# Kernel optimization log

Hardware: AMD Instinct MI355X
Metric: run time of the kernel (lower is better)

## Reference

```python
"""Bidirectional hybrid encoder layer (Hymba-style parallel head groups).

Each layer: one RMSNorm feeds one combined input projection whose columns are
partitioned between two head groups: (A) differential attention with a shared
T5 relative-position bias, and (B) a bidirectional Griffin RG-LRU block (centred
width-4 depthwise conv, forward + backward RG-LRU scans with separate gate/decay
parameters, GeLU output gate). Group outputs are concatenated and passed through
one output projection and a residual add, followed by a pre-normed SwiGLU FFN
with its own residual add. A final RMSNorm closes the trunk.

Inputs:  x (BATCH, SEQ, D_MODEL) float32 plus parameters (see setup_inputs).
Output:  (BATCH, SEQ, D_MODEL).
"""
import math
import jax, jax.numpy as jnp
from jax import lax

D_MODEL = 1024
BATCH = 8
SEQ = 4096
DEPTH = 1

D_ATTN = D_MODEL // 2
D_LRU = D_MODEL - D_ATTN
DIFF_HEAD_DIM = 64
N_DIFF_HEADS = D_ATTN // (2 * DIFF_HEAD_DIM)
DIFF_V_DIM = 2 * DIFF_HEAD_DIM
Q_BLOCK = 128
NUM_BUCKETS = 32
MAX_DISTANCE = 128
LRU_BLOCKS = 8
LRU_BLOCK_DIM = D_LRU // LRU_BLOCKS
CONV_WIDTH = 4
LRU_C = 8.0
D_FF = int(math.ceil(D_MODEL * 8 / 3 / 256) * 256)
D_IN = 3 * D_ATTN + 2 * D_LRU
NORM_EPS = 1e-6


def rms_norm(x, g):
    xf = x.astype(jnp.float32)
    y = xf * lax.rsqrt(jnp.mean(xf * xf, axis=-1, keepdims=True) + NORM_EPS)
    return (y * g.astype(jnp.float32)).astype(x.dtype)


def t5_bucket(rel):
    """Bidirectional T5 bucket of relative distance rel = key_pos - query_pos."""
    half = NUM_BUCKETS // 2
    ret = jnp.where(rel > 0, half, 0)
    n = jnp.abs(rel)
    max_exact = half // 2
    nf = jnp.maximum(n, 1).astype(jnp.float32)
    large = max_exact + (jnp.log(nf / max_exact) / math.log(MAX_DISTANCE / max_exact)
                         * (half - max_exact)).astype(jnp.int32)
    large = jnp.minimum(large, half - 1)
    return ret + jnp.where(n < max_exact, n, large)


def diff_attention(q, k, v, lam, rel_bias, subln_g, lambda_init):
    """q,k: (B,S,D_ATTN) -> heads (H,2,d); v: (B,S,D_ATTN) -> (H,2d). Returns (B,S,D_ATTN)."""
    B, S, _ = q.shape
    H, Dh, Dv = N_DIFF_HEADS, DIFF_HEAD_DIM, DIFF_V_DIM
    nb = S // Q_BLOCK
    q = q.reshape(B, S, H, 2, Dh)
    k = k.reshape(B, S, H, 2, Dh)
    v = v.reshape(B, S, H, Dv).transpose(0, 2, 1, 3)
    k1 = k[:, :, :, 0].transpose(0, 2, 1, 3)
    k2 = k[:, :, :, 1].transpose(0, 2, 1, 3)
    q1b = q[:, :, :, 0].transpose(0, 2, 1, 3).reshape(B, H, nb, Q_BLOCK, Dh).transpose(2, 0, 1, 3, 4)
    q2b = q[:, :, :, 1].transpose(0, 2, 1, 3).reshape(B, H, nb, Q_BLOCK, Dh).transpose(2, 0, 1, 3, 4)
    starts = jnp.arange(nb, dtype=jnp.int32) * Q_BLOCK
    key_pos = jnp.arange(S, dtype=jnp.int32)
    scale = 1.0 / math.sqrt(Dh)
    table = rel_bias.astype(jnp.float32)

    def one_block(args):
        q1_blk, q2_blk, start = args
        q_pos = start + jnp.arange(Q_BLOCK, dtype=jnp.int32)
        bucket = t5_bucket(key_pos[None, :] - q_pos[:, None])
        bias = table[bucket].transpose(2, 0, 1)[None]
        s1 = jnp.einsum('bhqd,bhkd->bhqk', q1_blk, k1).astype(jnp.float32) * scale + bias
        s2 = jnp.einsum('bhqd,bhkd->bhqk', q2_blk, k2).astype(jnp.float32) * scale + bias
        attn = jax.nn.softmax(s1, axis=-1) - lam * jax.nn.softmax(s2, axis=-1)
        return jnp.einsum('bhqk,bhkd->bhqd', attn.astype(v.dtype), v)

    o = lax.map(one_block, (q1b, q2b, starts))
    o = o.transpose(1, 0, 3, 2, 4).reshape(B, S, H, Dv)
    o = rms_norm(o, subln_g) * (1.0 - lambda_init)
    return o.reshape(B, S, H * Dv)


def block_diag_linear(x, w, b):
    """x: (B,S,D_LRU); w: (LRU_BLOCKS, bd, bd); b: (D_LRU,)."""
    B, S, _ = x.shape
    xb = x.reshape(B, S, LRU_BLOCKS, LRU_BLOCK_DIM)
    return jnp.einsum('bsnd,nde->bsne', xb, w).reshape(B, S, D_LRU) + b


def centred_depthwise_conv(x, w, b):
    """Width-4 centred depthwise conv over positions (offsets -2..+1). w: (4, D_LRU)."""
    S = x.shape[1]
    xp = jnp.pad(x, ((0, 0), (CONV_WIDTH // 2, CONV_WIDTH - 1 - CONV_WIDTH // 2), (0, 0)))
    out = sum(xp[:, t:t + S] * w[t] for t in range(CONV_WIDTH))
    return out + b


def rglru_direction(xc, w_r, b_r, w_i, b_i, lam, reverse):
    """One RG-LRU scan over positions. xc: (B,S,D_LRU) float32."""
    r = jax.nn.sigmoid(block_diag_linear(xc, w_r, b_r))
    i = jax.nn.sigmoid(block_diag_linear(xc, w_i, b_i))
    log_a = -LRU_C * r * jax.nn.softplus(-lam)
    a = jnp.exp(log_a)
    u = jnp.sqrt(-jnp.expm1(2.0 * log_a)) * (i * xc)

    def combine(left, right):
        a1, b1 = left
        a2, b2 = right
        return a1 * a2, a2 * b1 + b2

    _, h = lax.associative_scan(combine, (a, u), reverse=reverse, axis=1)
    return h


def bidirectional_rglru_group(xr, gr, conv_w, conv_b, w_rg, b_rg, w_ig, b_ig, lru_lambda):
    xf = xr.astype(jnp.float32)
    xc = centred_depthwise_conv(xf, conv_w.astype(jnp.float32), conv_b.astype(jnp.float32))
    h_fwd = rglru_direction(xc, w_rg[0].astype(jnp.float32), b_rg[0].astype(jnp.float32),
                            w_ig[0].astype(jnp.float32), b_ig[0].astype(jnp.float32),
                            lru_lambda[0].astype(jnp.float32), reverse=False)
    h_bwd = rglru_direction(xc, w_rg[1].astype(jnp.float32), b_rg[1].astype(jnp.float32),
                            w_ig[1].astype(jnp.float32), b_ig[1].astype(jnp.float32),
                            lru_lambda[1].astype(jnp.float32), reverse=True)
    y = jax.nn.gelu(gr.astype(jnp.float32)) * (h_fwd + h_bwd)
    return y.astype(xr.dtype)


def setup_inputs(seed: int = 0) -> dict:
    key = jax.random.key(seed)
    ks = jax.random.split(key, 24)
    f32 = jnp.float32

    def nrm(k, shape, scale):
        return jax.random.normal(k, shape, f32) * scale

    def gain(k, shape):
        return 1.0 + 0.05 * jax.random.normal(k, shape, f32)

    u = jax.random.uniform(ks[13], (DEPTH, 2, D_LRU), f32, 0.9, 0.999)
    a0 = u ** (1.0 / LRU_C)
    lru_lambda = jnp.log(a0) - jnp.log1p(-a0)
    return {
        "x": jax.random.normal(ks[0], (BATCH, SEQ, D_MODEL), f32),
        "attn_norm_g": gain(ks[1], (DEPTH, D_MODEL)),
        "w_in": nrm(ks[2], (DEPTH, D_MODEL, D_IN), D_MODEL ** -0.5),
        "lambda_q1": nrm(ks[3], (DEPTH, DIFF_HEAD_DIM), 0.1),
        "lambda_k1": nrm(ks[4], (DEPTH, DIFF_HEAD_DIM), 0.1),
        "lambda_q2": nrm(ks[5], (DEPTH, DIFF_HEAD_DIM), 0.1),
        "lambda_k2": nrm(ks[6], (DEPTH, DIFF_HEAD_DIM), 0.1),
        "subln_g": gain(ks[7], (DEPTH, DIFF_V_DIM)),
        "rel_bias": nrm(ks[8], (NUM_BUCKETS, N_DIFF_HEADS), 0.5),
        "conv_w": nrm(ks[9], (DEPTH, CONV_WIDTH, D_LRU), CONV_WIDTH ** -0.5),
        "conv_b": nrm(ks[10], (DEPTH, D_LRU), 0.01),
        "w_rg": nrm(ks[11], (DEPTH, 2, LRU_BLOCKS, LRU_BLOCK_DIM, LRU_BLOCK_DIM), LRU_BLOCK_DIM ** -0.5),
        "b_rg": nrm(ks[12], (DEPTH, 2, D_LRU), 0.01),
        "w_ig": nrm(ks[14], (DEPTH, 2, LRU_BLOCKS, LRU_BLOCK_DIM, LRU_BLOCK_DIM), LRU_BLOCK_DIM ** -0.5),
        "b_ig": nrm(ks[15], (DEPTH, 2, D_LRU), 0.01),
        "lru_lambda": lru_lambda,
        "w_out": nrm(ks[16], (DEPTH, D_MODEL, D_MODEL), D_MODEL ** -0.5),
        "ffn_norm_g": gain(ks[17], (DEPTH, D_MODEL)),
        "w_gate": nrm(ks[18], (DEPTH, D_MODEL, D_FF), D_MODEL ** -0.5),
        "w_up": nrm(ks[19], (DEPTH, D_MODEL, D_FF), D_MODEL ** -0.5),
        "w_down": nrm(ks[20], (DEPTH, D_FF, D_MODEL), D_FF ** -0.5),
        "final_norm_g": gain(ks[21], (D_MODEL,)),
    }


def reference(x, attn_norm_g, w_in, lambda_q1, lambda_k1, lambda_q2, lambda_k2, subln_g,
              rel_bias, conv_w, conv_b, w_rg, b_rg, w_ig, b_ig, lru_lambda, w_out,
              ffn_norm_g, w_gate, w_up, w_down, final_norm_g):
    h = x
    for l in range(DEPTH):
        lambda_init = 0.8 - 0.6 * math.exp(-0.3 * l)
        n = rms_norm(h, attn_norm_g[l])
        proj = jnp.einsum('bsd,de->bse', n, w_in[l])
        q, k, v, xr, gr = jnp.split(
            proj, [D_ATTN, 2 * D_ATTN, 3 * D_ATTN, 3 * D_ATTN + D_LRU], axis=-1)
        lam = (jnp.exp(jnp.sum(lambda_q1[l].astype(jnp.float32) * lambda_k1[l].astype(jnp.float32)))
               - jnp.exp(jnp.sum(lambda_q2[l].astype(jnp.float32) * lambda_k2[l].astype(jnp.float32)))
               + lambda_init)
        y_attn = diff_attention(q, k, v, lam, rel_bias, subln_g[l], lambda_init)
        y_lru = bidirectional_rglru_group(xr, gr, conv_w[l], conv_b[l], w_rg[l], b_rg[l],
                                          w_ig[l], b_ig[l], lru_lambda[l])
        mixed = jnp.concatenate([y_attn, y_lru], axis=-1)
        h = h + jnp.einsum('bse,ed->bsd', mixed, w_out[l])
        n2 = rms_norm(h, ffn_norm_g[l])
        g = jnp.einsum('bsd,df->bsf', n2, w_gate[l])
        up = jnp.einsum('bsd,df->bsf', n2, w_up[l])
        h = h + jnp.einsum('bsf,fd->bsd', jax.nn.silu(g) * up, w_down[l])
    return rms_norm(h, final_norm_g)
```

## Files before the change

### kernel.hip

```cpp
#include <hip/hip_runtime.h>
#include <hip/hip_cooperative_groups.h>
#include <cstdio>
#include <cstdint>
#include <cmath>
#define STAGE 4
namespace pg8 {
#define PG8_LAS __attribute__((address_space(3)))
typedef unsigned short bf16_t;
typedef short bf16x8 __attribute__((ext_vector_type(8)));
typedef float f32x4 __attribute__((ext_vector_type(4)));
typedef unsigned u32x4 __attribute__((ext_vector_type(4)));
constexpr int BM = 256, BK = 64, HALF = 128, HTB = HALF * BK * 2  , STAGE_BYTES = 8 * HTB, NXCD = 8, WGM = 8;

__host__ __device__ __forceinline__ int lds_byte(int r, int c) { const int st = (r >> 4) * 2 + (c >> 5), rr = r & 15, cc = c & 31, ob = rr * 64 + cc * 2; return st * 1024 + (ob ^ (((ob >> 9) & 1) << 5)); }
__host__ __device__ __forceinline__ void stage_rc(int b, int& R, int& C) { const int st = b / 1024, sb = b % 1024, swz = sb ^ (((sb >> 9) & 1) << 5); R = (st >> 1) * 16 + swz / 64; C = (st & 1) * 32 + (swz % 64) / 2; }
__host__ __device__ __forceinline__ int perm32(int rho) { const int n = rho >> 4, i = rho & 15; return 8 * (i >> 2) + 4 * n + (i & 3); }

struct Unit { int pm, pn; };
struct Gemm { const bf16_t* A; const bf16_t* Bt; int M, N, K; };

struct StaticOrder {
    int nM, nN, nwg, G, c;
    __host__ __device__ void init(int M, int N, int G_, int c_) { nM = M / BM; nN = N / BM; nwg = nM * nN; G = G_; c = c_; }
    __host__ __device__ bool next(int i, Unit& u) const {
// ... 25 lines not shown
#pragma unroll
                for (int bj = 0; bj < 2; ++bj) {
                    f32x4 v0 = acc[ai][bj][m][0], v1 = acc[ai][bj][m][1];
                    const int cs = half * 256 + bj * HALF + wc * 32 + 8 * fq;
                    if (sec == 0) { v0 = v0 * qscale; v1 = v1 * qscale; *(u32x4*)(Q + (size_t)row * 512 + cs) = pack8(v0, v1); }
                    else if (sec == 1) { const int h = half * 2 + bj, s = wc >> 1, chunk = 4 * (wc & 1) + fq;
                        *(u32x4*)(KT + ((((size_t)(b * 4 + h) * 2 + s) * 64 + t) * 8 + chunk) * 512 + rr * 8) = pack8(v0, v1); }
                    else if (sec == 2) { const int h = half * 2 + bj;
                        *(u32x4*)(VT + (((size_t)(b * 4 + h) * 64 + t) * 4 + wc) * 2048 + rr * 32 + 8 * fq) = pack8(v0, v1); }
                    else if (sec == 3) { *(u32x4*)(XR + (size_t)row * 512 + cs) = pack8(v0, v1); }
                    else { *(u32x4*)(GR + (size_t)row * 512 + cs) = pack8(v0, v1); }
                }
            }
    }
};
template <bool WRITE_HB> struct EpiResid {
    static constexpr bool PERM = false, AFTER_DRAIN = false;
    const float* base; float* out; bf16_t* hb; float* rss; int ldc;
    __device__ __forceinline__ void operator()(const f32x4 (&acc)[2][2][4][2], const Unit& u, int wr, int wc, int fr, int fq) const {
        const int col0 = u.pn * BM + wc * 32 + 4 * fq;
#pragma unroll
        for (int ai = 0; ai < 2; ++ai)
#pragma unroll
            for (int m = 0; m < 4; ++m) {
                const int row = u.pm * BM + ai * HALF + wr * 64 + m * 16 + fr; const size_t off = (size_t)row * ldc + col0; float ss = 0.f;
#pragma unroll
                for (int bj = 0; bj < 2; ++bj)
#pragma unroll
                    for (int n = 0; n < 2; ++n) {
                        const f32x4 bs = *(const f32x4*)(base + off + bj * HALF + n * 16); const f32x4 o = acc[ai][bj][m][n] + bs;
                        *(f32x4*)(out + off + bj * HALF + n * 16) = o;
                        if (WRITE_HB) { u32x2 w; w.x = cvt_pk_bf16(o[0], o[1]); w.y = cvt_pk_bf16(o[2], o[3]); *(u32x2*)(hb + off + bj * HALF + n * 16) = w; }
                        ss += (o[0] * o[0] + o[1] * o[1]) + (o[2] * o[2] + o[3] * o[3]);
                    }
                ss += __shfl_xor(ss, 16); ss += __shfl_xor(ss, 32);
                if (fq == 0) rss[(size_t)row * 16 + u.pn * 4 + wc] = ss;
            }
    }
};
struct EpiGateUp {
    static constexpr bool PERM = true, AFTER_DRAIN = false;
    bf16_t* act; const float* rss; int ldo; float eps;
    __device__ __forceinline__ void operator()(const f32x4 (&acc)[2][2][4][2], const Unit& u, int wr, int wc, int fr, int fq) const {
        const int col0 = u.pn * HALF + wc * 32 + 8 * fq;
#pragma unroll
        for (int ai = 0; ai < 2; ++ai)
#pragma unroll
            for (int m = 0; m < 4; ++m) {
                const int row = u.pm * BM + ai * HALF + wr * 64 + m * 16 + fr;
                const f32x4* rp = (const f32x4*)(rss + (size_t)row * 16); const f32x4 s0 = rp[0], s1 = rp[1], s2 = rp[2], s3 = rp[3];
                const float tot = ((s0[0] + s0[1]) + (s0[2] + s0[3])) + ((s1[0] + s1[1]) + (s1[2] + s1[3])) + ((s2[0] + s2[1]) + (s2[2] + s2[3])) + ((s3[0] + s3[1]) + (s3[2] + s3[3]));
                const float rstd = __builtin_amdgcn_rsqf(tot * (1.0f / 1024.0f) + eps);
                f32x4 o[2];
#pragma unroll
                for (int n = 0; n < 2; ++n) {
                    const f32x4 g = acc[ai][0][m][n] * rstd, up = acc[ai][1][m][n] * rstd;
#pragma unroll
                    for (int i = 0; i < 4; ++i) { const float e = __builtin_amdgcn_exp2f(g[i] * -1.4426950408889634f); o[n][i] = g[i] * __builtin_amdgcn_rcpf(1.0f + e) * up[i]; }
                }
                *(u32x4*)(act + (size_t)row * ldo + col0) = pack8(o[0], o[1]);
            }
    }
};
template <class Epi, class Sched, bool ALIGN_EPI = false, bool SP2 = false>
__device__ __forceinline__ void gemm_phase(PG8_LAS unsigned char* lds, const Gemm g, const Sched& S, const Epi& E) {
    const int tid = threadIdx.x, wid = __builtin_amdgcn_readfirstlane(tid >> 6), lane = tid & 63, wr = wid >> 2, wc = wid & 3, fr = lane & 15, fq = lane >> 4;
    const int K = g.K, nt = K / BK;
    unsigned voffA[2], voffB[2];
#pragma unroll
    for (int i = 0; i < 2; ++i) { int R, C; stage_rc(tid * 16 + i * 8192, R, C); const int Rb = Epi::PERM ? ((R & ~31) + perm32(R & 31)) : R;
        voffA[i] = (unsigned)(R * K + C) * 2u; voffB[i] = (unsigned)(Rb * K + C) * 2u; }
    const size_t kstep = (size_t)(BK * 2);
    const size_t hstep = (size_t)HALF * K * 2;
    const size_t tstep = 2 * hstep;
    const unsigned ldsw = (unsigned)wid * 1024u;
// ... 193 lines not shown
static_assert(WS_ACT + (size_t)M * DFF * 2 <= WS_MIXED, "act overlays Q..HF only");
constexpr int RING_BYTES = 131072, LDS_MISC = 131072, LDS_BYTES = 147456;

__device__ __forceinline__ unsigned cvt_pk_bf16(float lo, float hi) { return pg8::cvt_pk_bf16(lo, hi); }
__device__ __forceinline__ float bf2f(unsigned short b) { return __uint_as_float(((unsigned)b) << 16); }
__device__ __forceinline__ float wave_sum(float v) {
#pragma unroll
    for (int o = 1; o < 64; o <<= 1) v += __shfl_xor(v, o);
    return v;
}
__device__ __forceinline__ float fast_sigmoid(float x) { return __builtin_amdgcn_rcpf(1.0f + __builtin_amdgcn_exp2f(-LOG2E * x)); }

template <int MAP  >
__device__ __forceinline__ void p0_transpose_item(const float* W, int K, int N, bf16_t* WT, const float* gk, LAS float* scr, int item, int lane) {
    const int nblk = N / 32, kb = item / nblk, nb = item % nblk, k0 = 64 * kb, n0 = 32 * nb;
#pragma unroll 8
    for (int i = 0; i < 32; ++i) { const int kk = 2 * i + (lane >> 5); float v = W[(size_t)(k0 + kk) * N + n0 + (lane & 31)]; if (gk) v *= gk[k0 + kk]; scr[kk * 33 + (lane & 31)] = v; }
    asm volatile("s_waitcnt lgkmcnt(0)" ::: "memory");
    const int c = lane & 7;
#pragma unroll
    for (int j = 0; j < 4; ++j) { const int n = (lane >> 3) + 8 * j; const LAS float* s = scr + (8 * c) * 33 + n;
        u32x4 o; o.x = cvt_pk_bf16(s[0 * 33], s[1 * 33]); o.y = cvt_pk_bf16(s[2 * 33], s[3 * 33]); o.z = cvt_pk_bf16(s[4 * 33], s[5 * 33]); o.w = cvt_pk_bf16(s[6 * 33], s[7 * 33]);
        const int f = n0 + n; const int drow = (MAP == 0) ? f : (256 * (f >> 7) + (f & 127) + (MAP == 2 ? 128 : 0));
        *(u32x4*)(WT + (size_t)drow * K + k0 + 8 * c) = o; }
    asm volatile("s_waitcnt lgkmcnt(0)" ::: "memory");
}
__device__ __forceinline__ void rms_row_to_bf16(const float* xrow, const float* g, bf16_t* orow, int lane) {
    const f32x4* xr = (const f32x4*)xrow + lane; const f32x4* gr = (const f32x4*)g + lane;
    f32x4 v[4]; float s = 0.f;
#pragma unroll
    for (int j = 0; j < 4; ++j) { v[j] = xr[64 * j]; s += (v[j][0] * v[j][0] + v[j][1] * v[j][1]) + (v[j][2] * v[j][2] + v[j][3] * v[j][3]); }
    const float rstd = 1.0f / sqrtf(wave_sum(s) * (1.f / D) + EPS);
    u32x2* o8 = (u32x2*)orow + lane;
#pragma unroll
    for (int j = 0; j < 4; ++j) { const f32x4 gg = gr[64 * j]; u32x2 w; w.x = cvt_pk_bf16(v[j][0] * rstd * gg[0], v[j][1] * rstd * gg[1]); w.y = cvt_pk_bf16(v[j][2] * rstd * gg[2], v[j][3] * rstd * gg[3]); o8[64 * j] = w; }
}

namespace att {
constexpr int NT = S / 64, SLOT = 16384, LDS_K = 0, LDS_V = 3 * SLOT, LDS_OST = 4 * SLOT, LDS_X = 0;
constexpr int LDS_WSF = LDS_MISC, LDS_BIAS = LDS_MISC + 2048, LDS_TOT = LDS_MISC + 3072, LDS_CW = LDS_MISC + 5120;
constexpr int THR = 8;
typedef LAS const char* lds_cptr;
typedef short v4i16_t __attribute__((ext_vector_type(4)));
__device__ __forceinline__ int crow(int r, int hi) { return (r & 3) + 8 * (r >> 2) + 4 * hi; }
__device__ __forceinline__ void glds16(const void* gsrc, unsigned lds_dst) { unsigned keep;
    asm volatile("s_mov_b32 %0, m0\n\ts_mov_b32 m0, %2\n\ts_nop 0\n\tglobal_load_lds_dwordx4 %1, off\n\ts_mov_b32 m0, %0" : "=&s"(keep) : "v"(gsrc), "s"(lds_dst) : "memory"); }
__device__ __forceinline__ s16x4 vtr(lds_cptr p) { return __builtin_bit_cast(s16x4, __builtin_amdgcn_ds_read_tr16_b64_v4i16((LAS v4i16_t*)p)); }
#define ATT_MX3(a, b, c) __builtin_fmaxf(__builtin_fmaxf((a), (b)), (c))
__device__ __forceinline__ float rowmax(const f32x16& p0, const f32x16& p1) {
    float a = ATT_MX3(p0[0], p0[1], p1[0]), b = ATT_MX3(p0[2], p0[3], p1[1]); a = ATT_MX3(a, p1[2], p1[3]);
// ... 143 lines not shown
        bf16_t* Ow = MIXED + (rowbase + qw0) * 1024 + h * 128;
#pragma unroll
        for (int i = 0; i < 8; ++i) { const int row = i * 4 + (lane >> 4), ch = lane & 15; const u32x4 v = *(const LAS u32x4*)(stg + row * 128 + ch * 8); *(u32x4*)(Ow + (size_t)row * 1024 + ch * 8) = v; }
    }
    asm volatile("s_waitcnt vmcnt(0) lgkmcnt(0)\n\ts_barrier" ::: "memory");
#undef ATT_DMA_TILE
#undef ATT_ROT
}
}

namespace lru {
template <int N> __device__ __forceinline__ float dpp_shr(float v, float ident) {
    return __int_as_float(__builtin_amdgcn_update_dpp(__float_as_int(ident), __float_as_int(v), 0x110 + N, 0xF, 0xF, false));
}
#define LRU_MFMA16(a, b, c) __builtin_amdgcn_mfma_f32_16x16x32_bf16(a, b, c, 0, 0, 0)
__device__ __forceinline__ void lru_item(int b, int cg, const bf16_t* XR, const bf16_t* GR, float* HF, bf16_t* MIXED, LAS unsigned char* lds,
                                         const float* conv_w, const float* conv_b, const float* w_rg, const float* b_rg, const float* w_ig, const float* b_ig, const float* lru_lambda) {
    const int tid = threadIdx.x, lane = tid & 63, p = lane & 15, g = lane >> 4; const int wid = __builtin_amdgcn_readfirstlane(tid >> 6);
    const int n = cg >> 2, e16 = cg & 3, c0 = n * 64 + e16 * 16;
    const size_t rowbase = (size_t)b * S;
    LAS float* tot = (LAS float*)(lds + att::LDS_TOT);
    bf16x8 idf;
#pragma unroll
    for (int j = 0; j < 8; ++j) idf[j] = ((8 * g + j) == (16 * (e16 & 1) + p)) ? (short)0x3f80 : (short)0;
    int par = 0;
    LAS float* cwl = (LAS float*)(lds + att::LDS_CW);
    if (tid < 320) { const int j = tid >> 6, c = tid & 63; cwl[tid] = (j < 4) ? conv_w[j * 512 + n * 64 + c] : conv_b[n * 64 + c]; }
    __syncthreads();
    for (int dir = 0; dir < 2; ++dir) {
        bf16x8 wrf[2], wif[2];
#pragma unroll
        for (int ks = 0; ks < 2; ++ks) {
            unsigned wr_[4], wi_[4];
#pragma unroll
            for (int j2 = 0; j2 < 4; ++j2) { const int d = 32 * ks + 8 * g + 2 * j2; const size_t i0 = ((size_t)((dir * 8 + n) * 64 + d)) * 64 + e16 * 16 + p;
                wr_[j2] = cvt_pk_bf16(w_rg[i0], w_rg[i0 + 64]); wi_[j2] = cvt_pk_bf16(w_ig[i0], w_ig[i0 + 64]); }
            wrf[ks] = __builtin_bit_cast(bf16x8, (u32x4){wr_[0], wr_[1], wr_[2], wr_[3]}); wif[ks] = __builtin_bit_cast(bf16x8, (u32x4){wi_[0], wi_[1], wi_[2], wi_[3]});
        }
        float br[4], bi[4], sp8[4], carry[4];
#pragma unroll
        for (int r = 0; r < 4; ++r) { const int c = dir * 512 + c0 + 4 * g + r; br[r] = b_rg[c]; bi[r] = b_ig[c]; const float lm = lru_lambda[c]; sp8[r] = 8.0f * log1pf(expf(-lm)); carry[r] = 0.f; }
        for (int sc = 0; sc < 8; ++sc) {
            const int P0 = sc * 512 + wid * 64;
            f32x4 ar[4], ai[4], ax[4];
            {
                const int Pb = P0 + 4 * p; const int tlo = dir ? (S - 1 - Pb - 5) : (Pb - 2);
                bf16x8 xf[4][2];
#pragma unroll
                for (int ks = 0; ks < 2; ++ks) {
                    const int c8 = n * 64 + 32 * ks + 8 * g, cl8 = 32 * ks + 8 * g;
                    bf16x8 rowv[7];
#pragma unroll
                    for (int k = 0; k < 7; ++k) {
                        const int tt = tlo + k; const bool ok = (tt >= 0) && (tt < S); const int tc = tt < 0 ? 0 : (tt >= S ? S - 1 : tt);
                        const bf16x8 xv = *(const bf16x8*)(XR + (rowbase + tc) * 512 + c8);
                        rowv[k] = ok ? xv : (bf16x8){0, 0, 0, 0, 0, 0, 0, 0};
                    }
                    float wj[4][8], bb[8];
#pragma unroll
                    for (int j = 0; j < 4; ++j) { const f32x4 w0 = *(const LAS f32x4*)(cwl + j * 64 + cl8), w1 = *(const LAS f32x4*)(cwl + j * 64 + cl8 + 4);
#pragma unroll
                        for (int e = 0; e < 4; ++e) { wj[j][e] = w0[e]; wj[j][4 + e] = w1[e]; } }
                    { const f32x4 b0 = *(const LAS f32x4*)(cwl + 256 + cl8), b1 = *(const LAS f32x4*)(cwl + 256 + cl8 + 4);
#pragma unroll
                      for (int e = 0; e < 4; ++e) { bb[e] = b0[e]; bb[4 + e] = b1[e]; } }
#pragma unroll
                    for (int i = 0; i < 4; ++i) {
                        float a8[8];
#pragma unroll
                        for (int e = 0; e < 8; ++e) a8[e] = bb[e];
#pragma unroll
                        for (int j = 0; j < 4; ++j) { const int k = (dir ? 3 - i : i) + j;
#pragma unroll
                            for (int e = 0; e < 8; ++e) a8[e] += wj[j][e] * bf2f((unsigned short)rowv[k][e]); }
                        xf[i][ks] = __builtin_bit_cast(bf16x8, (u32x4){cvt_pk_bf16(a8[0], a8[1]), cvt_pk_bf16(a8[2], a8[3]), cvt_pk_bf16(a8[4], a8[5]), cvt_pk_bf16(a8[6], a8[7])});
                    }
                }
                const f32x4 z = (f32x4){0.f, 0.f, 0.f, 0.f};
#pragma unroll
                for (int i = 0; i < 4; ++i) {
                    ar[i] = LRU_MFMA16(wrf[0], xf[i][0], z); ar[i] = LRU_MFMA16(wrf[1], xf[i][1], ar[i]);
                    ai[i] = LRU_MFMA16(wif[0], xf[i][0], z); ai[i] = LRU_MFMA16(wif[1], xf[i][1], ai[i]);
                    ax[i] = LRU_MFMA16(idf, (e16 & 2) ? xf[i][1] : xf[i][0], z);
                }
            }
            float hh[4][4], cpp[4][4], Al[4], Hl[4];
#pragma unroll
            for (int r = 0; r < 4; ++r) {
                float h = 0.f, cp = 1.f;
#pragma unroll
                for (int i = 0; i < 4; ++i) {
                    const float rg = fast_sigmoid(ar[i][r] + br[r]), ig = fast_sigmoid(ai[i][r] + bi[r]);
                    const float la = -rg * sp8[r]; const float a_ = __builtin_amdgcn_exp2f(la * LOG2E);
                    const float x2 = 2.0f * la;
                    const float om = -x2 * (1.0f + x2 * (0.5f + x2 * ((1.0f / 6.0f) + x2 * ((1.0f / 24.0f) + x2 * ((1.0f / 120.0f) + x2 * (1.0f / 720.0f))))));
                    const float u_ = __builtin_sqrtf(om) * (ig * ax[i][r]);
                    h = a_ * h + u_; cp = a_ * cp; hh[i][r] = h; cpp[i][r] = cp;
                }
                Al[r] = cp; Hl[r] = h;
            }
#define LRU_KS(NN) do { _Pragma("unroll") for (int r = 0; r < 4; ++r) { const float Ap = dpp_shr<NN>(Al[r], 1.0f), Hp = dpp_shr<NN>(Hl[r], 0.0f); Hl[r] = Al[r] * Hp + Hl[r]; Al[r] = Al[r] * Ap; } } while (0)
            LRU_KS(1); LRU_KS(2); LRU_KS(4); LRU_KS(8);
#undef LRU_KS
            float Aex[4], Hex[4];
#pragma unroll
            for (int r = 0; r < 4; ++r) { Aex[r] = dpp_shr<1>(Al[r], 1.0f); Hex[r] = dpp_shr<1>(Hl[r], 0.0f); }
            if (p == 15) {
#pragma unroll
                for (int r = 0; r < 4; ++r) { tot[((par * 8 + wid) * 16 + 4 * g + r) * 2] = Al[r]; tot[((par * 8 + wid) * 16 + 4 * g + r) * 2 + 1] = Hl[r]; }
            }
            asm volatile("s_waitcnt lgkmcnt(0)\n\ts_barrier" ::: "memory");
            float cin[4];
#pragma unroll
            for (int r = 0; r < 4; ++r) cin[r] = 0.f;
#pragma unroll
            for (int w = 0; w < 8; ++w) {
                const f32x4 t0 = *(const LAS f32x4*)(tot + ((par * 8 + w) * 16 + 4 * g) * 2), t1 = *(const LAS f32x4*)(tot + ((par * 8 + w) * 16 + 4 * g) * 2 + 4);
                const float Aw[4] = {t0[0], t0[2], t1[0], t1[2]}, Hw[4] = {t0[1], t0[3], t1[1], t1[3]};
#pragma unroll
                for (int r = 0; r < 4; ++r) { if (w == wid) cin[r] = carry[r]; carry[r] = Aw[r] * carry[r] + Hw[r]; }
            }
            par ^= 1;
            float cl[4];
#pragma unroll
            for (int r = 0; r < 4; ++r) cl[r] = Aex[r] * cin[r] + Hex[r];
#pragma unroll
            for (int i = 0; i < 4; ++i) {
                const int P = P0 + 4 * p + i; const int tok = dir ? (S - 1 - P) : P;
                f32x4 hv;
#pragma unroll
                for (int r = 0; r < 4; ++r) hv[r] = hh[i][r] + cpp[i][r] * cl[r];
                float* hfp = HF + (rowbase + tok) * 512 + c0 + 4 * g;
                if (dir == 0) *(f32x4*)hfp = hv;
                else {
                    const f32x4 hf = *(const f32x4*)hfp; const u32x2 gv = *(const u32x2*)(GR + (rowbase + tok) * 512 + c0 + 4 * g);
                    const float gr4[4] = {__uint_as_float(gv.x << 16), __uint_as_float(gv.x & 0xffff0000u), __uint_as_float(gv.y << 16), __uint_as_float(gv.y & 0xffff0000u)};
                    float y[4];
#pragma unroll
                    for (int r = 0; r < 4; ++r) { const float x = gr4[r]; const float gl = x * fast_sigmoid(1.5957691216057308f * (x + 0.044715f * x * x * x)); y[r] = gl * (hv[r] + hf[r]); }
                    u32x2 w; w.x = cvt_pk_bf16(y[0], y[1]); w.y = cvt_pk_bf16(y[2], y[3]);
                    *(u32x2*)(MIXED + (rowbase + tok) * 1024 + 512 + c0 + 4 * g) = w;
                }
            }
        }
        __syncthreads();
    }
}
}
struct Args { const float* in[22]; float* out; unsigned char* ws; int ph_lo, ph_hi; };
constexpr int N_PHASES = 7;

__global__ void __launch_bounds__(NWAVES * 64, 2) mk_fwd(Args args) {
    extern __shared__ __attribute__((aligned(16))) unsigned char lds_raw[];
    LAS unsigned char* lds = (LAS unsigned char*)lds_raw;
    const int tid = threadIdx.x, lane = tid & 63; const int wave = __builtin_amdgcn_readfirstlane(tid >> 6);
    const int G = gridDim.x, bx = blockIdx.x; const int vcu = (G % 8 == 0) ? (bx % 8) * (G / 8) + bx / 8 : bx;
    unsigned char* ws = args.ws;
    const float* x = args.in[0]; float* out = args.out;
    bf16_t* WIN = (bf16_t*)(ws + WS_WIN); bf16_t* WOUT = (bf16_t*)(ws + WS_WOUT); bf16_t* WGU = (bf16_t*)(ws + WS_WGU); bf16_t* WDN = (bf16_t*)(ws + WS_WDN);
    float* RSS1 = (float*)(ws + WS_RSS1); float* RSS2 = (float*)(ws + WS_RSS2);
    bf16_t* XN = (bf16_t*)(ws + WS_XN); bf16_t* HB = XN;
    bf16_t* Qb = (bf16_t*)(ws + WS_Q); bf16_t* KT = (bf16_t*)(ws + WS_KT); bf16_t* VT = (bf16_t*)(ws + WS_VT); bf16_t* XR = (bf16_t*)(ws + WS_XR); bf16_t* GR = (bf16_t*)(ws + WS_GR);
    float* HF = (float*)(ws + WS_HF); bf16_t* MIXED = (bf16_t*)(ws + WS_MIXED); bf16_t* ACT = (bf16_t*)(ws + WS_ACT);
    const int lo = args.ph_lo, hi = args.ph_hi;
    volatile LAS unsigned* bst = (volatile LAS unsigned*)(lds + LDS_MISC + 8192);
// ... 10 lines not shown
#define SEAM(k) do { if (IN(k) && IN((k) + 1)) { xb::xcd_barrier(bar); } } while (0)

    if (IN(0)) for (int rep = 0; rep < REPS(0); ++rep) {
        LAS float* scr = (LAS float*)(lds + wave * 16384);
        const int gw = vcu * NWAVES + wave, NGW = G * NWAVES;
        constexpr int I_IN = (D / 64) * (DIN / 32), I_OUT = (D / 64) * (D / 32), I_G = (D / 64) * (DFF / 32), I_DN = (DFF / 64) * (D / 32);
        constexpr int NITEMS = I_IN + I_OUT + 2 * I_G + I_DN;
        for (int it = gw; it < NITEMS; it += NGW) {
            int r = it;
            if (r < I_IN) { p0_transpose_item<0>(args.in[2], D, DIN, WIN, nullptr, scr, r, lane); continue; } r -= I_IN;
            if (r < I_OUT) { p0_transpose_item<0>(args.in[16], D, D, WOUT, nullptr, scr, r, lane); continue; } r -= I_OUT;
            if (r < I_G) { p0_transpose_item<1>(args.in[18], D, DFF, WGU, args.in[17], scr, r, lane); continue; } r -= I_G;
            if (r < I_G) { p0_transpose_item<2>(args.in[19], D, DFF, WGU, args.in[17], scr, r, lane); continue; } r -= I_G;
            p0_transpose_item<0>(args.in[20], DFF, D, WDN, nullptr, scr, r, lane);
        }
        for (int m = gw; m < M; m += NGW) rms_row_to_bf16(x + (size_t)m * D, args.in[1], XN + (size_t)m * D, lane);
        REPSYNC(0, rep);
    }
    SEAM(0);
    if (IN(1)) for (int rep = 0; rep < REPS(1); ++rep) {
        pg8::Gemm g{XN, WIN, M, DIN, D}; pg8::StaticOrder So; So.init(M, DIN, G, bx);
        pg8::EpiInProj E{Qb, KT, VT, XR, GR, QSCALE};
        pg8::gemm_phase<pg8::EpiInProj, pg8::StaticOrder, true, true>(lds, g, So, E);
        REPSYNC(1, rep);
    }
    SEAM(1);
    if (IN(2)) {
        float lam;
        { float s1 = 0.f, s2 = 0.f; for (int i = 0; i < 64; ++i) { s1 += args.in[3][i] * args.in[4][i]; s2 += args.in[5][i] * args.in[6][i]; } lam = expf(s1) - expf(s2) + 0.2f; }
        for (int rep = 0; rep < REPS(20); ++rep)
        for (int rnd = 0; rnd * G + vcu < NB * NH * 32; ++rnd) {
            const int u = rnd * G + vcu; int b_, h_, qb_;
            if (G == 256) { b_ = vcu >> 5; h_ = rnd; qb_ = vcu & 31; } else { qb_ = u & 31; h_ = (u >> 5) & 3; b_ = u >> 7; }
            att::attn_unit(b_, h_, qb_, Qb, KT, VT, MIXED, lds, lam, args.in[7], args.in[8]);
        }
        for (int rep = 0; rep < REPS(21); ++rep)
        for (int it = vcu; it < NB * 32; it += G) {
            const int b_ = it >> 5, cg = it & 31;
            lru::lru_item(b_, cg, XR, GR, HF, MIXED, lds, args.in[9], args.in[10], args.in[11], args.in[12], args.in[13], args.in[14], args.in[15]);
        }
    }
    SEAM(2);
    if (IN(3)) for (int rep = 0; rep < REPS(3); ++rep) {
        pg8::Gemm g{MIXED, WOUT, M, D, D}; pg8::StaticOrder So; So.init(M, D, G, bx);
        pg8::EpiResid<true> E{x, out, HB, RSS1, D};
        pg8::gemm_phase<pg8::EpiResid<true>, pg8::StaticOrder, true, true>(lds, g, So, E);
        REPSYNC(3, rep);
    }
    SEAM(3);
    if (IN(4)) for (int rep = 0; rep < REPS(4); ++rep) {
        pg8::Gemm g{HB, WGU, M, 2 * DFF, D}; pg8::StaticOrder So; So.init(M, 2 * DFF, G, bx);
        pg8::EpiGateUp E{ACT, RSS1, DFF, EPS};
        pg8::gemm_phase<pg8::EpiGateUp, pg8::StaticOrder, true, true>(lds, g, So, E);
        REPSYNC(4, rep);
    }
    SEAM(4);
    if (IN(5)) {
        pg8::Gemm g{ACT, WDN, M, D, DFF}; pg8::StaticOrder So; So.init(M, D, G, bx);
        pg8::EpiResid<false> E{out, out, nullptr, RSS2, D};
        pg8::gemm_phase<pg8::EpiResid<false>, pg8::StaticOrder, true, true>(lds, g, So, E);
    }
    SEAM(5);
    if (IN(6)) {
        const int gw = vcu * NWAVES + wave, NGW = G * NWAVES; const f32x4* gf = (const f32x4*)args.in[21] + lane;
        for (int m = gw; m < M; m += NGW) {
            const f32x4* rp = (const f32x4*)(RSS2 + (size_t)m * 16); const f32x4 s0 = rp[0], s1 = rp[1], s2 = rp[2], s3 = rp[3];
            const float tot = ((s0[0] + s0[1]) + (s0[2] + s0[3])) + ((s1[0] + s1[1]) + (s1[2] + s1[3])) + ((s2[0] + s2[1]) + (s2[2] + s2[3])) + ((s3[0] + s3[1]) + (s3[2] + s3[3]));
            const float rstd = 1.0f / sqrtf(tot * (1.0f / D) + EPS);
            f32x4* orow = (f32x4*)(out + (size_t)m * D) + lane;
#pragma unroll
            for (int j = 0; j < 4; ++j) { const f32x4 v = orow[64 * j], gg = gf[64 * j]; orow[64 * j] = v * rstd * gg; }
        }
    }
#if REP_PHASE == 99
    for (int i = 0; i < 20; ++i) xb::xcd_barrier(bar);
#endif
#undef IN
#undef SEAM
}
}
namespace dbg {
using namespace mk;
__global__ void __launch_bounds__(256) k_unpack_proj(const bf16_t* Qb, const bf16_t* KT, const bf16_t* VT, const bf16_t* XR, const bf16_t* GR, float* q, float* k, float* v, float* xr, float* gr) {
    const size_t idx = (size_t)blockIdx.x * 256 + threadIdx.x;
    const int c = (int)(idx & 511); const int row = (int)(idx >> 9); const int b = row >> 12, tok = row & 4095, t = tok >> 6, rr = tok & 63;
    q[idx] = bf2f(Qb[idx]) * (1.0f / QSCALE);
// ... 55 lines not shown
```

Measured before the change: 1.544 ms.

## Fuse final RMSNorm into down-proj epilogue and streamline LRU conv/gates

Measured after the change: 1.401 ms. -9.3%, faster.

```diff
diff --git a/kernel.hip b/kernel.hip
--- a/kernel.hip
+++ b/kernel.hip
@@ -63,7 +63,7 @@
             }
     }
 };
-template <bool WRITE_HB> struct EpiResid {
+template <bool WRITE_HB, bool WRITE_F32 = true> struct EpiResid {
     static constexpr bool PERM = false, AFTER_DRAIN = false;
     const float* base; float* out; bf16_t* hb; float* rss; int ldc;
     __device__ __forceinline__ void operator()(const f32x4 (&acc)[2][2][4][2], const Unit& u, int wr, int wc, int fr, int fq) const {
@@ -78,7 +78,7 @@
 #pragma unroll
                     for (int n = 0; n < 2; ++n) {
                         const f32x4 bs = *(const f32x4*)(base + off + bj * HALF + n * 16); const f32x4 o = acc[ai][bj][m][n] + bs;
-                        *(f32x4*)(out + off + bj * HALF + n * 16) = o;
+                        if (WRITE_F32) *(f32x4*)(out + off + bj * HALF + n * 16) = o;
                         if (WRITE_HB) { u32x2 w; w.x = cvt_pk_bf16(o[0], o[1]); w.y = cvt_pk_bf16(o[2], o[3]); *(u32x2*)(hb + off + bj * HALF + n * 16) = w; }
                         ss += (o[0] * o[0] + o[1] * o[1]) + (o[2] * o[2] + o[3] * o[3]);
                     }
@@ -108,6 +108,75 @@
                     for (int i = 0; i < 4; ++i) { const float e = __builtin_amdgcn_exp2f(g[i] * -1.4426950408889634f); o[n][i] = g[i] * __builtin_amdgcn_rcpf(1.0f + e) * up[i]; }
                 }
                 *(u32x4*)(act + (size_t)row * ldo + col0) = pack8(o[0], o[1]);
+            }
+    }
+};
+
+struct EpiDownNorm {
+    static constexpr bool PERM = false, AFTER_DRAIN = true;
+    const bf16_t* hb; float* out; const float* gain; float* xbuf; unsigned* cnt; int ldc; float eps;
+    __device__ __forceinline__ void fused(f32x4 (&acc)[2][2][4][2], const Unit& u, int wr, int wc, int fr, int fq, PG8_LAS unsigned char* lds, int wid, int lane) const {
+        PG8_LAS float* P = (PG8_LAS float*)lds;
+        PG8_LAS float* Sx = (PG8_LAS float*)(lds + 4096);
+        PG8_LAS unsigned* flag = (PG8_LAS unsigned*)(lds + 4096 + 1024);
+        const int col0 = u.pn * BM + wc * 32 + 4 * fq;
+#pragma unroll
+        for (int ai = 0; ai < 2; ++ai)
+#pragma unroll
+            for (int m = 0; m < 4; ++m) {
+                const int r = ai * HALF + wr * 64 + m * 16 + fr; const size_t off = (size_t)(u.pm * BM + r) * ldc + col0; float ss = 0.f;
+#pragma unroll
+                for (int bj = 0; bj < 2; ++bj)
+#pragma unroll
+                    for (int n = 0; n < 2; ++n) {
+                        const u32x2 hv = *(const u32x2*)(hb + off + bj * HALF + n * 16);
+                        const f32x4 h4 = (f32x4){__uint_as_float(hv.x << 16), __uint_as_float(hv.x & 0xffff0000u), __uint_as_float(hv.y << 16), __uint_as_float(hv.y & 0xffff0000u)};
+                        const f32x4 o = acc[ai][bj][m][n] + h4; acc[ai][bj][m][n] = o;
+                        ss += (o[0] * o[0] + o[1] * o[1]) + (o[2] * o[2] + o[3] * o[3]);
+                    }
+                ss += __shfl_xor(ss, 16); ss += __shfl_xor(ss, 32);
+                if (fq == 0) P[r * 4 + wc] = ss;
+            }
+        asm volatile("s_waitcnt lgkmcnt(0)" ::: "memory"); __builtin_amdgcn_s_barrier(); asm volatile("" ::: "memory");
+        const int row = wid * 32 + (lane & 31);
+        if (lane < 32) {
+            const float s = (P[row * 4 + 0] + P[row * 4 + 1]) + (P[row * 4 + 2] + P[row * 4 + 3]);
+            __hip_atomic_store(xbuf + (size_t)(u.pm * BM + row) * 4 + u.pn, s, __ATOMIC_RELAXED, __HIP_MEMORY_SCOPE_AGENT);
+        }
+        asm volatile("s_waitcnt vmcnt(0)" ::: "memory");
+        if (lane == 0) __hip_atomic_fetch_add(cnt + 64 * u.pm, 1u, __ATOMIC_RELAXED, __HIP_MEMORY_SCOPE_AGENT);
+        if (wid == 0) {
+            unsigned sp = 0;
+            for (;;) {
+                if ((unsigned)__builtin_amdgcn_readfirstlane(__hip_atomic_load(cnt + 64 * u.pm, __ATOMIC_RELAXED, __HIP_MEMORY_SCOPE_AGENT)) >= 32u) break;
+                if (++sp > (1u << 22)) break;
+                __builtin_amdgcn_s_sleep(2);
+            }
+            __builtin_amdgcn_fence(__ATOMIC_ACQUIRE, "agent");
+            if (lane == 0) flag[0] = 0u;
+        }
+        asm volatile("s_waitcnt vmcnt(0) lgkmcnt(0)" ::: "memory"); __builtin_amdgcn_s_barrier(); asm volatile("" ::: "memory");
+        if (lane < 32) {
+            const float* slot = xbuf + (size_t)(u.pm * BM + row) * 4;
+            const float a = __hip_atomic_load(slot + 0, __ATOMIC_RELAXED, __HIP_MEMORY_SCOPE_AGENT), b = __hip_atomic_load(slot + 1, __ATOMIC_RELAXED, __HIP_MEMORY_SCOPE_AGENT),
+                        c = __hip_atomic_load(slot + 2, __ATOMIC_RELAXED, __HIP_MEMORY_SCOPE_AGENT), d = __hip_atomic_load(slot + 3, __ATOMIC_RELAXED, __HIP_MEMORY_SCOPE_AGENT);
+            Sx[row] = 1.0f / sqrtf(((a + b) + (c + d)) * (1.0f / 1024.0f) + eps);
+        }
+        asm volatile("s_waitcnt lgkmcnt(0)" ::: "memory"); __builtin_amdgcn_s_barrier(); asm volatile("" ::: "memory");
+        f32x4 gv[2][2];
+#pragma unroll
+        for (int bj = 0; bj < 2; ++bj)
+#pragma unroll
+            for (int n = 0; n < 2; ++n) gv[bj][n] = *(const f32x4*)(gain + col0 + bj * HALF + n * 16);
+#pragma unroll
+        for (int ai = 0; ai < 2; ++ai)
+#pragma unroll
+            for (int m = 0; m < 4; ++m) {
+                const int r = ai * HALF + wr * 64 + m * 16 + fr; const float rs = Sx[r]; const size_t off = (size_t)(u.pm * BM + r) * ldc + col0;
+#pragma unroll
+                for (int bj = 0; bj < 2; ++bj)
+#pragma unroll
+                    for (int n = 0; n < 2; ++n) *(f32x4*)(out + off + bj * HALF + n * 16) = acc[ai][bj][m][n] * rs * gv[bj][n];
             }
     }
 };
@@ -331,7 +400,7 @@
 template <int MAP  >
 __device__ __forceinline__ void p0_transpose_item(const float* W, int K, int N, bf16_t* WT, const float* gk, LAS float* scr, int item, int lane) {
     const int nblk = N / 32, kb = item / nblk, nb = item % nblk, k0 = 64 * kb, n0 = 32 * nb;
-#pragma unroll 8
+#pragma unroll
     for (int i = 0; i < 32; ++i) { const int kk = 2 * i + (lane >> 5); float v = W[(size_t)(k0 + kk) * N + n0 + (lane & 31)]; if (gk) v *= gk[k0 + kk]; scr[kk * 33 + (lane & 31)] = v; }
     asm volatile("s_waitcnt lgkmcnt(0)" ::: "memory");
     const int c = lane & 7;
@@ -342,15 +411,30 @@
         *(u32x4*)(WT + (size_t)drow * K + k0 + 8 * c) = o; }
     asm volatile("s_waitcnt lgkmcnt(0)" ::: "memory");
 }
-__device__ __forceinline__ void rms_row_to_bf16(const float* xrow, const float* g, bf16_t* orow, int lane) {
-    const f32x4* xr = (const f32x4*)xrow + lane; const f32x4* gr = (const f32x4*)g + lane;
-    f32x4 v[4]; float s = 0.f;
-#pragma unroll
-    for (int j = 0; j < 4; ++j) { v[j] = xr[64 * j]; s += (v[j][0] * v[j][0] + v[j][1] * v[j][1]) + (v[j][2] * v[j][2] + v[j][3] * v[j][3]); }
-    const float rstd = 1.0f / sqrtf(wave_sum(s) * (1.f / D) + EPS);
-    u32x2* o8 = (u32x2*)orow + lane;
-#pragma unroll
-    for (int j = 0; j < 4; ++j) { const f32x4 gg = gr[64 * j]; u32x2 w; w.x = cvt_pk_bf16(v[j][0] * rstd * gg[0], v[j][1] * rstd * gg[1]); w.y = cvt_pk_bf16(v[j][2] * rstd * gg[2], v[j][3] * rstd * gg[3]); o8[64 * j] = w; }
+template <int NR>
+__device__ __forceinline__ void rms_rows_to_bf16(const float* xrow, const float* g, bf16_t* orow, int lane) {
+    const f32x4* gr = (const f32x4*)g + lane;
+    f32x4 v[NR][4]; float s[NR];
+#pragma unroll
+    for (int q = 0; q < NR; ++q) { const f32x4* xr = (const f32x4*)(xrow + (size_t)q * D) + lane;
+#pragma unroll
+        for (int j = 0; j < 4; ++j) v[q][j] = __builtin_nontemporal_load(xr + 64 * j); }
+#pragma unroll
+    for (int q = 0; q < NR; ++q) { float a = 0.f;
+#pragma unroll
+        for (int j = 0; j < 4; ++j) a += (v[q][j][0] * v[q][j][0] + v[q][j][1] * v[q][j][1]) + (v[q][j][2] * v[q][j][2] + v[q][j][3] * v[q][j][3]);
+        s[q] = a; }
+#pragma unroll
+    for (int o = 1; o < 64; o <<= 1)
+#pragma unroll
+        for (int q = 0; q < NR; ++q) s[q] += __shfl_xor(s[q], o);
+    f32x4 gg[4];
+#pragma unroll
+    for (int j = 0; j < 4; ++j) gg[j] = gr[64 * j];
+#pragma unroll
+    for (int q = 0; q < NR; ++q) { const float rstd = 1.0f / sqrtf(s[q] * (1.f / D) + EPS); u32x2* o8 = (u32x2*)(orow + (size_t)q * D) + lane;
+#pragma unroll
+        for (int j = 0; j < 4; ++j) { u32x2 w; w.x = cvt_pk_bf16(v[q][j][0] * rstd * gg[j][0], v[q][j][1] * rstd * gg[j][1]); w.y = cvt_pk_bf16(v[q][j][2] * rstd * gg[j][2], v[q][j][3] * rstd * gg[j][3]); o8[64 * j] = w; } }
 }
 
 namespace att {
@@ -524,11 +608,20 @@
     return __int_as_float(__builtin_amdgcn_update_dpp(__float_as_int(ident), __float_as_int(v), 0x110 + N, 0xF, 0xF, false));
 }
 #define LRU_MFMA16(a, b, c) __builtin_amdgcn_mfma_f32_16x16x32_bf16(a, b, c, 0, 0, 0)
+__device__ __forceinline__ void lru_rows(bf16x8 (&rowv)[2][7], __amdgpu_buffer_rsrc_t xsrd, int dir, int Pb, int ch0) {
+#pragma unroll
+    for (int k = 0; k < 7; ++k) {
+        const int tt = dir ? (S - Pb - k) : (Pb - 2 + k);
+#pragma unroll
+        for (int ks = 0; ks < 2; ++ks) rowv[ks][k] = __builtin_bit_cast(bf16x8, __builtin_amdgcn_raw_buffer_load_b128(xsrd, (tt * 512 + ch0 + 32 * ks) * 2, 0, 0));
+    }
+}
 __device__ __forceinline__ void lru_item(int b, int cg, const bf16_t* XR, const bf16_t* GR, float* HF, bf16_t* MIXED, LAS unsigned char* lds,
                                          const float* conv_w, const float* conv_b, const float* w_rg, const float* b_rg, const float* w_ig, const float* b_ig, const float* lru_lambda) {
     const int tid = threadIdx.x, lane = tid & 63, p = lane & 15, g = lane >> 4; const int wid = __builtin_amdgcn_readfirstlane(tid >> 6);
     const int n = cg >> 2, e16 = cg & 3, c0 = n * 64 + e16 * 16;
     const size_t rowbase = (size_t)b * S;
+    const __amdgpu_buffer_rsrc_t XRb = __builtin_amdgcn_make_buffer_rsrc((void*)(XR + rowbase * 512), (short)0, S * 512 * 2, 0x00020000); const int ch0 = n * 64 + 8 * g;
     LAS float* tot = (LAS float*)(lds + att::LDS_TOT);
     bf16x8 idf;
 #pragma unroll
@@ -549,62 +642,68 @@
         }
         float br[4], bi[4], sp8[4], carry[4];
 #pragma unroll
-        for (int r = 0; r < 4; ++r) { const int c = dir * 512 + c0 + 4 * g + r; br[r] = b_rg[c]; bi[r] = b_ig[c]; const float lm = lru_lambda[c]; sp8[r] = 8.0f * log1pf(expf(-lm)); carry[r] = 0.f; }
+        for (int r = 0; r < 4; ++r) { const int c = dir * 512 + c0 + 4 * g + r; br[r] = b_rg[c] * -LOG2E; bi[r] = b_ig[c] * -LOG2E; const float lm = lru_lambda[c]; sp8[r] = 8.0f * LOG2E * log1pf(expf(-lm)); carry[r] = 0.f; }
+        LAS u32x4* lst = (LAS u32x4*)lds + tid;
+        lst[0 * 512] = __builtin_bit_cast(u32x4, wrf[0]); lst[1 * 512] = __builtin_bit_cast(u32x4, wrf[1]); lst[2 * 512] = __builtin_bit_cast(u32x4, wif[0]); lst[3 * 512] = __builtin_bit_cast(u32x4, wif[1]);
+        lst[4 * 512] = __builtin_bit_cast(u32x4, (f32x4){br[0], br[1], br[2], br[3]}); lst[5 * 512] = __builtin_bit_cast(u32x4, (f32x4){bi[0], bi[1], bi[2], bi[3]}); lst[6 * 512] = __builtin_bit_cast(u32x4, (f32x4){sp8[0], sp8[1], sp8[2], sp8[3]}); lst[7 * 512] = __builtin_bit_cast(u32x4, idf);
         for (int sc = 0; sc < 8; ++sc) {
-            const int P0 = sc * 512 + wid * 64;
+            const int P0 = sc * 512 + wid * 64, Pb = P0 + 4 * p;
             f32x4 ar[4], ai[4], ax[4];
             {
-                const int Pb = P0 + 4 * p; const int tlo = dir ? (S - 1 - Pb - 5) : (Pb - 2);
-                bf16x8 xf[4][2];
+                bf16x8 rowv[2][7];
+                lru_rows(rowv, XRb, dir, Pb, ch0);
+                int zoff = 0; asm volatile("" : "+v"(zoff));
+                const LAS float* cwi = cwl + zoff;
+                const LAS u32x4* lsi = (const LAS u32x4*)lds + tid + zoff;
+                const bf16x8 wrf0 = __builtin_bit_cast(bf16x8, lsi[0 * 512]), wrf1 = __builtin_bit_cast(bf16x8, lsi[1 * 512]), wif0 = __builtin_bit_cast(bf16x8, lsi[2 * 512]), wif1 = __builtin_bit_cast(bf16x8, lsi[3 * 512]), idf_ = __builtin_bit_cast(bf16x8, lsi[7 * 512]);
+                u32x4 xfu[4][2];
 #pragma unroll
                 for (int ks = 0; ks < 2; ++ks) {
-                    const int c8 = n * 64 + 32 * ks + 8 * g, cl8 = 32 * ks + 8 * g;
-                    bf16x8 rowv[7];
-#pragma unroll
-                    for (int k = 0; k < 7; ++k) {
-                        const int tt = tlo + k; const bool ok = (tt >= 0) && (tt < S); const int tc = tt < 0 ? 0 : (tt >= S ? S - 1 : tt);
-                        const bf16x8 xv = *(const bf16x8*)(XR + (rowbase + tc) * 512 + c8);
-                        rowv[k] = ok ? xv : (bf16x8){0, 0, 0, 0, 0, 0, 0, 0};
-                    }
-                    float wj[4][8], bb[8];
-#pragma unroll
-                    for (int j = 0; j < 4; ++j) { const f32x4 w0 = *(const LAS f32x4*)(cwl + j * 64 + cl8), w1 = *(const LAS f32x4*)(cwl + j * 64 + cl8 + 4);
-#pragma unroll
-                        for (int e = 0; e < 4; ++e) { wj[j][e] = w0[e]; wj[j][4 + e] = w1[e]; } }
-                    { const f32x4 b0 = *(const LAS f32x4*)(cwl + 256 + cl8), b1 = *(const LAS f32x4*)(cwl + 256 + cl8 + 4);
-#pragma unroll
-                      for (int e = 0; e < 4; ++e) { bb[e] = b0[e]; bb[4 + e] = b1[e]; } }
-#pragma unroll
-                    for (int i = 0; i < 4; ++i) {
-                        float a8[8];
-#pragma unroll
-                        for (int e = 0; e < 8; ++e) a8[e] = bb[e];
-#pragma unroll
-                        for (int j = 0; j < 4; ++j) { const int k = (dir ? 3 - i : i) + j;
-#pragma unroll
-                            for (int e = 0; e < 8; ++e) a8[e] += wj[j][e] * bf2f((unsigned short)rowv[k][e]); }
-                        xf[i][ks] = __builtin_bit_cast(bf16x8, (u32x4){cvt_pk_bf16(a8[0], a8[1]), cvt_pk_bf16(a8[2], a8[3]), cvt_pk_bf16(a8[4], a8[5]), cvt_pk_bf16(a8[6], a8[7])});
+#pragma unroll
+                    for (int eh = 0; eh < 2; ++eh) {
+                        const int cl4 = 32 * ks + 8 * g + 4 * eh;
+                        f32x4 wj[4];
+#pragma unroll
+                        for (int j = 0; j < 4; ++j) wj[j] = *(const LAS f32x4*)(cwi + (dir ? 3 - j : j) * 64 + cl4);
+                        const f32x4 bb = *(const LAS f32x4*)(cwi + 256 + cl4);
+                        f32x4 xr[7];
+#pragma unroll
+                        for (int k = 0; k < 7; ++k) { const u32x4 rw = __builtin_bit_cast(u32x4, rowv[ks][k]); const unsigned d0 = rw[2 * eh], d1 = rw[2 * eh + 1];
+                            xr[k] = (f32x4){__uint_as_float(d0 << 16), __uint_as_float(d0 & 0xffff0000u), __uint_as_float(d1 << 16), __uint_as_float(d1 & 0xffff0000u)}; }
+#pragma unroll
+                        for (int i = 0; i < 4; ++i) {
+                            f32x4 a4 = bb;
+#pragma unroll
+                            for (int j = 0; j < 4; ++j) a4 += wj[j] * xr[i + j];
+                            xfu[i][ks][2 * eh] = cvt_pk_bf16(a4[0], a4[1]); xfu[i][ks][2 * eh + 1] = cvt_pk_bf16(a4[2], a4[3]);
+                        }
+                        __builtin_amdgcn_sched_barrier(0);
                     }
                 }
+                bf16x8 xf[4][2];
+#pragma unroll
+                for (int i = 0; i < 4; ++i) { xf[i][0] = __builtin_bit_cast(bf16x8, xfu[i][0]); xf[i][1] = __builtin_bit_cast(bf16x8, xfu[i][1]); }
                 const f32x4 z = (f32x4){0.f, 0.f, 0.f, 0.f};
 #pragma unroll
                 for (int i = 0; i < 4; ++i) {
-                    ar[i] = LRU_MFMA16(wrf[0], xf[i][0], z); ar[i] = LRU_MFMA16(wrf[1], xf[i][1], ar[i]);
-                    ai[i] = LRU_MFMA16(wif[0], xf[i][0], z); ai[i] = LRU_MFMA16(wif[1], xf[i][1], ai[i]);
-                    ax[i] = LRU_MFMA16(idf, (e16 & 2) ? xf[i][1] : xf[i][0], z);
+                    ar[i] = LRU_MFMA16(wrf0, xf[i][0], z); ar[i] = LRU_MFMA16(wrf1, xf[i][1], ar[i]);
+                    ai[i] = LRU_MFMA16(wif0, xf[i][0], z); ai[i] = LRU_MFMA16(wif1, xf[i][1], ai[i]);
+                    ax[i] = LRU_MFMA16(idf_, (e16 & 2) ? xf[i][1] : xf[i][0], z);
                 }
             }
             float hh[4][4], cpp[4][4], Al[4], Hl[4];
+            int zoff2 = 0; asm volatile("" : "+v"(zoff2));
+            const LAS f32x4* lsg = (const LAS f32x4*)lds + tid + zoff2;
+            const f32x4 brv = lsg[4 * 512], biv = lsg[5 * 512], spv = lsg[6 * 512];
 #pragma unroll
             for (int r = 0; r < 4; ++r) {
                 float h = 0.f, cp = 1.f;
 #pragma unroll
                 for (int i = 0; i < 4; ++i) {
-                    const float rg = fast_sigmoid(ar[i][r] + br[r]), ig = fast_sigmoid(ai[i][r] + bi[r]);
-                    const float la = -rg * sp8[r]; const float a_ = __builtin_amdgcn_exp2f(la * LOG2E);
-                    const float x2 = 2.0f * la;
-                    const float om = -x2 * (1.0f + x2 * (0.5f + x2 * ((1.0f / 6.0f) + x2 * ((1.0f / 24.0f) + x2 * ((1.0f / 120.0f) + x2 * (1.0f / 720.0f))))));
-                    const float u_ = __builtin_sqrtf(om) * (ig * ax[i][r]);
+                    const float rg = __builtin_amdgcn_rcpf(1.0f + __builtin_amdgcn_exp2f(ar[i][r] * -LOG2E + brv[r])), ig = __builtin_amdgcn_rcpf(1.0f + __builtin_amdgcn_exp2f(ai[i][r] * -LOG2E + biv[r]));
+                    const float a_ = __builtin_amdgcn_exp2f(-rg * spv[r]);
+                    const float om = __builtin_fmaf(-a_, a_, 1.0f);
+                    const float u_ = __builtin_amdgcn_sqrtf(om) * (ig * ax[i][r]);
                     h = a_ * h + u_; cp = a_ * cp; hh[i][r] = h; cpp[i][r] = cp;
                 }
                 Al[r] = cp; Hl[r] = h;
@@ -631,23 +730,26 @@
                 for (int r = 0; r < 4; ++r) { if (w == wid) cin[r] = carry[r]; carry[r] = Aw[r] * carry[r] + Hw[r]; }
             }
             par ^= 1;
+            f32x4 hfv[4]; u32x2 gv[4];
+            if (dir) {
+#pragma unroll
+                for (int i = 0; i < 4; ++i) { const int tok = S - 1 - (Pb + i); hfv[i] = *(const f32x4*)(HF + (rowbase + tok) * 512 + c0 + 4 * g); gv[i] = *(const u32x2*)(GR + (rowbase + tok) * 512 + c0 + 4 * g); }
+            }
             float cl[4];
 #pragma unroll
             for (int r = 0; r < 4; ++r) cl[r] = Aex[r] * cin[r] + Hex[r];
 #pragma unroll
             for (int i = 0; i < 4; ++i) {
-                const int P = P0 + 4 * p + i; const int tok = dir ? (S - 1 - P) : P;
+                const int P = Pb + i; const int tok = dir ? (S - 1 - P) : P;
                 f32x4 hv;
 #pragma unroll
                 for (int r = 0; r < 4; ++r) hv[r] = hh[i][r] + cpp[i][r] * cl[r];
-                float* hfp = HF + (rowbase + tok) * 512 + c0 + 4 * g;
-                if (dir == 0) *(f32x4*)hfp = hv;
+                if (dir == 0) *(f32x4*)(HF + (rowbase + tok) * 512 + c0 + 4 * g) = hv;
                 else {
-                    const f32x4 hf = *(const f32x4*)hfp; const u32x2 gv = *(const u32x2*)(GR + (rowbase + tok) * 512 + c0 + 4 * g);
-                    const float gr4[4] = {__uint_as_float(gv.x << 16), __uint_as_float(gv.x & 0xffff0000u), __uint_as_float(gv.y << 16), __uint_as_float(gv.y & 0xffff0000u)};
+                    const float gr4[4] = {__uint_as_float(gv[i].x << 16), __uint_as_float(gv[i].x & 0xffff0000u), __uint_as_float(gv[i].y << 16), __uint_as_float(gv[i].y & 0xffff0000u)};
                     float y[4];
 #pragma unroll
-                    for (int r = 0; r < 4; ++r) { const float x = gr4[r]; const float gl = x * fast_sigmoid(1.5957691216057308f * (x + 0.044715f * x * x * x)); y[r] = gl * (hv[r] + hf[r]); }
+                    for (int r = 0; r < 4; ++r) { const float x = gr4[r]; const float gl = x * fast_sigmoid(1.5957691216057308f * (x + 0.044715f * x * x * x)); y[r] = gl * (hv[r] + hfv[i][r]); }
                     u32x2 w; w.x = cvt_pk_bf16(y[0], y[1]); w.y = cvt_pk_bf16(y[2], y[3]);
                     *(u32x2*)(MIXED + (rowbase + tok) * 1024 + 512 + c0 + 4 * g) = w;
                 }
@@ -658,7 +760,7 @@
 }
 }
 struct Args { const float* in[22]; float* out; unsigned char* ws; int ph_lo, ph_hi; };
-constexpr int N_PHASES = 7;
+constexpr int N_PHASES = 6;
 
 __global__ void __launch_bounds__(NWAVES * 64, 2) mk_fwd(Args args) {
     extern __shared__ __attribute__((aligned(16))) unsigned char lds_raw[];
@@ -699,7 +801,7 @@
             if (r < I_G) { p0_transpose_item<2>(args.in[19], D, DFF, WGU, args.in[17], scr, r, lane); continue; } r -= I_G;
             p0_transpose_item<0>(args.in[20], DFF, D, WDN, nullptr, scr, r, lane);
         }
-        for (int m = gw; m < M; m += NGW) rms_row_to_bf16(x + (size_t)m * D, args.in[1], XN + (size_t)m * D, lane);
+        for (int m = gw * 4; m < M; m += NGW * 4) rms_rows_to_bf16<4>(x + (size_t)m * D, args.in[1], XN + (size_t)m * D, lane);
         REPSYNC(0, rep);
     }
     SEAM(0);
@@ -728,8 +830,8 @@
     SEAM(2);
     if (IN(3)) for (int rep = 0; rep < REPS(3); ++rep) {
         pg8::Gemm g{MIXED, WOUT, M, D, D}; pg8::StaticOrder So; So.init(M, D, G, bx);
-        pg8::EpiResid<true> E{x, out, HB, RSS1, D};
-        pg8::gemm_phase<pg8::EpiResid<true>, pg8::StaticOrder, true, true>(lds, g, So, E);
+        pg8::EpiResid<true, false> E{x, out, HB, RSS1, D};
+        pg8::gemm_phase<pg8::EpiResid<true, false>, pg8::StaticOrder, true, true>(lds, g, So, E);
         REPSYNC(3, rep);
     }
     SEAM(3);
@@ -741,20 +843,15 @@
     }
     SEAM(4);
     if (IN(5)) {
-        pg8::Gemm g{ACT, WDN, M, D, DFF}; pg8::StaticOrder So; So.init(M, D, G, bx);
-        pg8::EpiResid<false> E{out, out, nullptr, RSS2, D};
-        pg8::gemm_phase<pg8::EpiResid<false>, pg8::StaticOrder, true, true>(lds, g, So, E);
-    }
-    SEAM(5);
-    if (IN(6)) {
-        const int gw = vcu * NWAVES + wave, NGW = G * NWAVES; const f32x4* gf = (const f32x4*)args.in[21] + lane;
-        for (int m = gw; m < M; m += NGW) {
-            const f32x4* rp = (const f32x4*)(RSS2 + (size_t)m * 16); const f32x4 s0 = rp[0], s1 = rp[1], s2 = rp[2], s3 = rp[3];
-            const float tot = ((s0[0] + s0[1]) + (s0[2] + s0[3])) + ((s1[0] + s1[1]) + (s1[2] + s1[3])) + ((s2[0] + s2[1]) + (s2[2] + s2[3])) + ((s3[0] + s3[1]) + (s3[2] + s3[3]));
-            const float rstd = 1.0f / sqrtf(tot * (1.0f / D) + EPS);
-            f32x4* orow = (f32x4*)(out + (size_t)m * D) + lane;
-#pragma unroll
-            for (int j = 0; j < 4; ++j) { const f32x4 v = orow[64 * j], gg = gf[64 * j]; orow[64 * j] = v * rstd * gg; }
+        if (G == 256) {
+#pragma unroll 1
+            for (int half = 0; half < 2; ++half) {
+                const size_t r0 = (size_t)half * (M / 2);
+                pg8::Gemm g{ACT + r0 * DFF, WDN, M / 2, D, DFF}; pg8::StaticOrder So; So.init(M / 2, D, G, bx);
+                pg8::EpiDownNorm E{HB + r0 * D, out + r0 * D, args.in[21], RSS2 + r0 * 4, (unsigned*)ws + 4096 + 64 * 64 * half, D, EPS};
+                pg8::gemm_phase<pg8::EpiDownNorm, pg8::StaticOrder, false, true>(lds, g, So, E);
+                __syncthreads();
+            }
         }
     }
 #if REP_PHASE == 99
```
